# Kernel optimization log

Measured on AMD Instinct MI355X. Metric: run time of the kernel, lower is better.

The kernel has to match this reference:

```python
"""Hybrid bidirectional encoder trunk (DEPTH=2 interleaved layers), applied to two request groups with the same weights.

Layer i: h = RMSNorm(x); z = h @ w_in[i] (one combined input projection) whose columns are partitioned into
  [token-mixer group (3*MIX_WIDTH) | memory cross-attention queries (XATTN_WIDTH) | SiLU gate (BRANCH_WIDTH)].
  token mixer (i mod 2):
    0: gated short convolution  B * conv3_centred(C * u)   (depthwise, width 3, bidirectional)
    1: 2-D neighbourhood attention over the (ROWS, GRID_W) token grid, min(8, ROWS) x 16 clamped window,
       learned per-head bias over the 2-D offset
  memory branch: 4-head cross-attention into RMSNorm(mem) (256 memory tokens)
  y = concat(mixer_out, memory_out) * silu(gate); x = x + y @ w_out[i].
Final RMSNorm.
Inputs:  x_prompt (BATCH, SEQ, D_MODEL), x_sample (DEC_BATCH, DEC_SEQ, D_MODEL),
         mem_prompt (BATCH, N_MEM, D_MODEL), mem_sample (DEC_BATCH, N_MEM, D_MODEL), weights.
Outputs: (y_prompt (BATCH, SEQ, D_MODEL), y_sample (DEC_BATCH, DEC_SEQ, D_MODEL)).
"""
import jax, jax.numpy as jnp
from jax import lax
import numpy as np

D_MODEL = 1024
BATCH = 4
SEQ = 8192
DEPTH = 2
DEC_BATCH = 1
DEC_SEQ = 16384

GRID_W = 64
N_MEM = 256
MIX_WIDTH = 3 * D_MODEL // 2
XATTN_WIDTH = D_MODEL // 2
BRANCH_WIDTH = MIX_WIDTH + XATTN_WIDTH
IN_WIDTH = 3 * MIX_WIDTH + XATTN_WIDTH + BRANCH_WIDTH
NA_HEAD_DIM = 64
NA_HEADS = MIX_WIDTH // NA_HEAD_DIM
XATTN_HEADS = 4
XATTN_HEAD_DIM = XATTN_WIDTH // XATTN_HEADS
CONV_WIDTH = 3
NA_WIN_H = 8
NA_WIN_W = 16
NA_QBLOCK_W = 16
NA_KBLOCK_W = NA_QBLOCK_W + NA_WIN_W
N_CONV_LAYERS = (DEPTH + 1) // 2
N_NA_LAYERS = DEPTH // 2
RMS_EPS = 1e-6
NEG_INF = -1e30


def rms_norm(x, w):
    x32 = x.astype(jnp.float32)
    y = x32 * lax.rsqrt(jnp.mean(x32 * x32, axis=-1, keepdims=True) + RMS_EPS)
    return (y * w.astype(jnp.float32)).astype(x.dtype)


def short_conv_mixer(b_gate, c_gate, u, conv_w, conv_b):
    seq = u.shape[1]
    half = CONV_WIDTH // 2
    v = jnp.pad(c_gate * u, ((0, 0), (half, half), (0, 0)))
    conv = sum(v[:, j:j + seq] * conv_w[j] for j in range(CONV_WIDTH)) + conv_b
    return b_gate * conv


def _na_column_tables():
    n_cb = GRID_W // NA_QBLOCK_W
    qcol = np.arange(GRID_W).reshape(n_cb, NA_QBLOCK_W)
    kstart = np.clip(np.arange(n_cb) * NA_QBLOCK_W - NA_WIN_W // 2, 0, GRID_W - NA_KBLOCK_W)
    kcol = kstart[:, None] + np.arange(NA_KBLOCK_W)[None, :]
    cstart = np.clip(qcol - NA_WIN_W // 2, 0, GRID_W - NA_WIN_W)
    rel = kcol[:, None, :] - cstart[:, :, None]
    valid = (rel >= 0) & (rel < NA_WIN_W)
    dx = np.clip(kcol[:, None, :] - qcol[:, :, None] + NA_WIN_W - 1, 0, 2 * NA_WIN_W - 2)
    return kcol.astype(np.int32), valid, dx.astype(np.int32)


def neighborhood_attention(q, k, v, rpb):
    bsz, seq = q.shape[0], q.shape[1]
    rows = seq // GRID_W
    win_h = min(NA_WIN_H, rows)
    n_cb = GRID_W // NA_QBLOCK_W
    kcol_np, valid_np, dx_np = _na_column_tables()
    kcol = jnp.asarray(kcol_np)
    mask = jnp.asarray(valid_np)[:, :, None, :]
    dx = jnp.asarray(dx_np)
    scale = NA_HEAD_DIM ** -0.5
    kg = k.reshape(bsz, rows, GRID_W, NA_HEADS, NA_HEAD_DIM)
    vg = v.reshape(bsz, rows, GRID_W, NA_HEADS, NA_HEAD_DIM)
    q_rows = jnp.moveaxis(q.reshape(bsz, rows, GRID_W, NA_HEADS, NA_HEAD_DIM), 1, 0)
    q_rows = q_rows.reshape(rows, bsz, n_cb, NA_QBLOCK_W, NA_HEADS, NA_HEAD_DIM)

    def one_row(args):
        r, q_r = args
        r0 = jnp.clip(r - win_h // 2, 0, rows - win_h)
        k_r = lax.dynamic_slice_in_dim(kg, r0, win_h, axis=1)
        v_r = lax.dynamic_slice_in_dim(vg, r0, win_h, axis=1)
        k_b = k_r[:, :, kcol]
        v_b = v_r[:, :, kcol]
        s = jnp.einsum('bnihd,banjhd->bhniaj', q_r, k_b).astype(jnp.float32) * scale
        dy = r0 + jnp.arange(win_h) - r + NA_WIN_H - 1
        bias = rpb[:, dy[:, None, None, None], dx[None]]
        s = s + jnp.transpose(bias, (0, 2, 3, 1, 4)).astype(jnp.float32)
        s = jnp.where(mask, s, NEG_INF)
        p = jax.nn.softmax(s.reshape(s.shape[:4] + (-1,)), axis=-1).reshape(s.shape)
        o = jnp.einsum('bhniaj,banjhd->bnihd', p.astype(v_b.dtype), v_b)
        return o.reshape(bsz, GRID_W, NA_HEADS, NA_HEAD_DIM)

    out = lax.map(one_row, (jnp.arange(rows), q_rows))
    return jnp.moveaxis(out, 0, 1).reshape(bsz, seq, NA_HEADS * NA_HEAD_DIM)


def memory_attention(q, mem_k, mem_v):
    bsz, seq = q.shape[0], q.shape[1]
    s = jnp.einsum('bshd,bmhd->bhsm', q, mem_k).astype(jnp.float32) * (XATTN_HEAD_DIM ** -0.5)
    p = jax.nn.softmax(s, axis=-1)
    o = jnp.einsum('bhsm,bmhd->bshd', p.astype(mem_v.dtype), mem_v)
    return o.reshape(bsz, seq, XATTN_WIDTH)


def _trunk(x, mem, norm_w, w_in, w_out, mem_norm_w, w_mem_kv, conv_w, conv_b, na_rpb, final_norm_w):
    bsz, seq, _ = x.shape
    splits = [MIX_WIDTH, 2 * MIX_WIDTH, 3 * MIX_WIDTH, 3 * MIX_WIDTH + XATTN_WIDTH]
    for i in range(DEPTH):
        h = rms_norm(x, norm_w[i])
        z = h @ w_in[i]
        p0, p1, p2, q_mem, gate = jnp.split(z, splits, axis=-1)
        if i % 2 == 0:
            mix = short_conv_mixer(p0, p1, p2, conv_w[i // 2], conv_b[i // 2])
        else:
            hs = (bsz, seq, NA_HEADS, NA_HEAD_DIM)
            mix = neighborhood_attention(p0.reshape(hs), p1.reshape(hs), p2.reshape(hs), na_rpb[i // 2])
        mkv = rms_norm(mem, mem_norm_w[i]) @ w_mem_kv[i]
        mk, mv = jnp.split(mkv, 2, axis=-1)
        ms = (mem.shape[0], mem.shape[1], XATTN_HEADS, XATTN_HEAD_DIM)
        xo = memory_attention(q_mem.reshape(bsz, seq, XATTN_HEADS, XATTN_HEAD_DIM), mk.reshape(ms), mv.reshape(ms))
        y = jnp.concatenate([mix, xo], axis=-1) * jax.nn.silu(gate)
        x = x + y @ w_out[i]
    return rms_norm(x, final_norm_w)


def setup_inputs(seed: int = 0) -> dict:
    key = jax.random.key(seed)
    ks = jax.random.split(key, 13)
    f32 = jnp.float32

    def nrm(k, shape, s):
        return jax.random.normal(k, shape, f32) * s

    return {
        'x_prompt': nrm(ks[0], (BATCH, SEQ, D_MODEL), 1.0),
        'x_sample': nrm(ks[1], (DEC_BATCH, DEC_SEQ, D_MODEL), 1.0),
        'mem_prompt': nrm(ks[2], (BATCH, N_MEM, D_MODEL), 1.0),
        'mem_sample': nrm(ks[3], (DEC_BATCH, N_MEM, D_MODEL), 1.0),
        'norm_w': 1.0 + nrm(ks[4], (DEPTH, D_MODEL), 0.02),
        'w_in': nrm(ks[5], (DEPTH, D_MODEL, IN_WIDTH), D_MODEL ** -0.5),
        'w_out': nrm(ks[6], (DEPTH, BRANCH_WIDTH, D_MODEL), BRANCH_WIDTH ** -0.5),
        'mem_norm_w': 1.0 + nrm(ks[7], (DEPTH, D_MODEL), 0.02),
        'w_mem_kv': nrm(ks[8], (DEPTH, D_MODEL, 2 * XATTN_WIDTH), D_MODEL ** -0.5),
        'conv_w': nrm(ks[9], (N_CONV_LAYERS, CONV_WIDTH, MIX_WIDTH), CONV_WIDTH ** -0.5),
        'conv_b': nrm(ks[10], (N_CONV_LAYERS, MIX_WIDTH), 0.02),
        'na_rpb': nrm(ks[11], (N_NA_LAYERS, NA_HEADS, 2 * NA_WIN_H - 1, 2 * NA_WIN_W - 1), 0.1),
        'final_norm_w': 1.0 + nrm(ks[12], (D_MODEL,), 0.02),
    }


def reference(x_prompt, x_sample, mem_prompt, mem_sample, norm_w, w_in, w_out, mem_norm_w, w_mem_kv,
              conv_w, conv_b, na_rpb, final_norm_w):
    y_prompt = _trunk(x_prompt, mem_prompt, norm_w, w_in, w_out, mem_norm_w, w_mem_kv,
                      conv_w, conv_b, na_rpb, final_norm_w)
    y_sample = _trunk(x_sample, mem_sample, norm_w, w_in, w_out, mem_norm_w, w_mem_kv,
                      conv_w, conv_b, na_rpb, final_norm_w)
    return (y_prompt, y_sample)
```

## Files before the change

kernel.hip:

```cpp
#include <hip/hip_runtime.h>
#include <cstdio>
#include <cstdint>
namespace pg8 {
#define PG8_LAS __attribute__((address_space(3)))
typedef unsigned short bf16_t;
typedef short bf16x8 __attribute__((ext_vector_type(8)));
typedef float f32x4 __attribute__((ext_vector_type(4)));
typedef unsigned u32x4 __attribute__((ext_vector_type(4)));
constexpr int BM = 256, BK = 64, HALF = 128, HTB = HALF * BK * 2  , STAGE_BYTES = 8 * HTB, NXCD = 8, WGM = 8;

__host__ __device__ __forceinline__ int lds_byte(int r, int c) { const int st = (r >> 4) * 2 + (c >> 5), rr = r & 15, cc = c & 31, ob = rr * 64 + cc * 2; return st * 1024 + (ob ^ (((ob >> 9) & 1) << 5)); }
__host__ __device__ __forceinline__ void stage_rc(int b, int& R, int& C) { const int st = b / 1024, sb = b % 1024, swz = sb ^ (((sb >> 9) & 1) << 5); R = (st >> 1) * 16 + swz / 64; C = (st & 1) * 32 + (swz % 64) / 2; }
__host__ __device__ __forceinline__ int perm32(int rho) { const int n = rho >> 4, i = rho & 15; return 8 * (i >> 2) + 4 * n + (i & 3); }

struct Unit { int pm, pn; };
struct Gemm { const bf16_t* A; const bf16_t* Bt; int M, N, K; };

struct StaticOrder {
    int nM, nN, nwg, G, c;
    __host__ __device__ void init(int M, int N, int G_, int c_) { nM = M / BM; nN = N / BM; nwg = nM * nN; G = G_; c = c_; }
    __host__ __device__ bool next(int i, Unit& u) const {
        const long L = (long)i * G + c; if (L >= nwg) return false;
        int wgid = (int)L; { const int q = nwg / NXCD, r = nwg % NXCD, xcd = wgid % NXCD, off = wgid / NXCD; wgid = (xcd < r ? xcd * (q + 1) : r * (q + 1) + (xcd - r) * q) + off; }
        const int nig = WGM * nN, gid = wgid / nig, fm = gid * WGM, gsz = (nM - fm) < WGM ? (nM - fm) : WGM;
// ... 40 lines not shown
    }
};
struct EpiResF32 {
    static constexpr bool PERM = false, AFTER_DRAIN = false;
    const float* base; float* out; int ldc;
    __device__ __forceinline__ void operator()(const f32x4 (&acc)[2][2][4][2], const Unit& u, int wr, int wc, int fr, int fq) const {
        const int row0 = u.pm * BM + wr * 64 + fr, col0 = u.pn * BM + wc * 32 + 4 * fq;
#pragma unroll
        for (int ai = 0; ai < 2; ++ai)
#pragma unroll
            for (int m = 0; m < 4; ++m) { const size_t off = (size_t)(row0 + ai * HALF + m * 16) * ldc + col0;
#pragma unroll
                for (int bj = 0; bj < 2; ++bj)
#pragma unroll
                    for (int n = 0; n < 2; ++n) { const f32x4 bs = *(const f32x4*)(base + off + bj * HALF + n * 16); *(f32x4*)(out + off + bj * HALF + n * 16) = bs + acc[ai][bj][m][n]; }
                if (m & 1) asm volatile("" ::: "memory"); }
    }
};
template <class Epi, class Sched, bool ALIGN_EPI = false, bool SP2 = false>
__device__ __forceinline__ void gemm_phase(PG8_LAS unsigned char* lds, const Gemm g, const Sched& S, const Epi& E, const int tid) {
    const int wid = __builtin_amdgcn_readfirstlane(tid >> 6), lane = tid & 63, wr = wid >> 2, wc = wid & 3, fr = lane & 15, fq = lane >> 4;
    const int K = g.K, nt = K / BK;
    unsigned voffA[2], voffB[2];
#pragma unroll
    for (int i = 0; i < 2; ++i) { int R, C; stage_rc(tid * 16 + i * 8192, R, C); const int Rb = Epi::PERM ? ((R & ~31) + perm32(R & 31)) : R;
        voffA[i] = (unsigned)(R * K + C) * 2u; voffB[i] = (unsigned)(Rb * K + C) * 2u; }
    const size_t kstep = (size_t)(BK * 2);
    const size_t hstep = (size_t)HALF * K * 2;
    const size_t tstep = 2 * hstep;
    const unsigned ldsw = (unsigned)wid * 1024u;
// ... 109 lines not shown
#endif
constexpr int NWAVES = 8;
constexpr int DM = 1024, INW = 7168, BRW = 2048, MIXW = 1536, XW = 512;
constexpr int TOK = 49152, CH = 16384, NCH = 3;
constexpr int MEMROWS = 1280;
constexpr int NAH = 24, XH = 4;
constexpr int ZQ = 0, ZK = 1536, ZV = 3072, ZQM = 4608, ZG = 5120;
constexpr float RMS_EPS = 1e-6f;
constexpr size_t MiB = 1u << 20;
constexpr size_t WS_CTL = 0, CTL_ZERO_BYTES = 1 * MiB;
constexpr size_t WS_W1T = 2 * MiB;
constexpr size_t WS_W2T = 30 * MiB;
constexpr size_t WS_WKVT = 38 * MiB;
constexpr size_t WS_MEMN = 42 * MiB;
constexpr size_t WS_MKV = 47 * MiB;
constexpr size_t WS_HB = 52 * MiB;
constexpr size_t WS_Y = 148 * MiB;
constexpr size_t WS_Z = 212 * MiB;
constexpr size_t WS_KIMG = 436 * MiB;
constexpr size_t WS_VTIMG = 439 * MiB;
constexpr size_t WS_END = 442 * MiB;
constexpr int CW_BAR = 4096;
constexpr int RING_OFF = 0, RING_BYTES = 131072;
constexpr int LDSCTL_OFF = RING_BYTES, MISC_OFF = LDSCTL_OFF + 320;
constexpr int LDS_BYTES = 163840;
constexpr int PH_PREP = 0, PH_MKV = 1, PH_IMG = 2, PH_L0 = 3, PH_PER_LAYER = 10, NPHASE = 23;

#define GAS __attribute__((address_space(1)))
#define LAS __attribute__((address_space(3)))
typedef unsigned short bf16;
typedef unsigned v4u __attribute__((ext_vector_type(4)));
typedef float f32x4 __attribute__((ext_vector_type(4)));
typedef GAS unsigned gu32;
#define RLX_AGENT __ATOMIC_RELAXED, __HIP_MEMORY_SCOPE_AGENT
#define LDS_WAIT() asm volatile("s_waitcnt lgkmcnt(0)" ::: "memory")
__device__ __forceinline__ unsigned f2bf(float f) { unsigned u = __builtin_bit_cast(unsigned, f); return (u + 0x7fffu + ((u >> 16) & 1u)) >> 16; }
__device__ __forceinline__ unsigned pk2(float lo, float hi) { return f2bf(lo) | (f2bf(hi) << 16); }
__device__ __forceinline__ float bf2f(unsigned short b) { return __uint_as_float((unsigned)b << 16); }
__device__ __forceinline__ float bflo(unsigned w) { return __uint_as_float(w << 16); }
__device__ __forceinline__ float bfhi(unsigned w) { return __uint_as_float(w & 0xffff0000u); }
__device__ __forceinline__ float silu(float g) { return g / (1.0f + __expf(-g)); }
// ... 67 lines not shown
            const unsigned og = xb_add(&bar[XB_TOP], 1u);
            const unsigned tg = og / nx;
            if (og + 1u == (tg + 1u) * nx) xb_add(&bar[XB_TOPGEN], 1u);
            else XB_SPIN(xb_ld(&bar[XB_TOPGEN]) == tg, bar);
            __builtin_amdgcn_fence(__ATOMIC_ACQUIRE, "agent");
            xb_add(&bar[XB_XGEN(b.x)], 1u);
            asm volatile("s_waitcnt vmcnt(0)" ::: "memory");
        } else {
            XB_SPIN(xb_ld(&bar[XB_XGEN(b.x)]) == gen, bar);
            __builtin_amdgcn_fence(__ATOMIC_ACQUIRE, "agent");
            asm volatile("s_waitcnt vmcnt(0)" ::: "memory");
        }
    }
    __syncthreads();
}
__device__ __forceinline__ void transpose_item(const float* W, int K, int N, bf16* WT, LAS float* scr, int item, int lane) {
    const int nblk = N / 32, kb = item / nblk, nb = item % nblk, k0 = 64 * kb, n0 = 32 * nb;
#pragma unroll 8
    for (int i = 0; i < 32; ++i) { const int kk = 2 * i + (lane >> 5); scr[kk * 33 + (lane & 31)] = W[(size_t)(k0 + kk) * N + n0 + (lane & 31)]; }
    LDS_WAIT(); asm volatile("" ::: "memory");
    const int c = lane & 7;
#pragma unroll
    for (int j = 0; j < 4; ++j) { const int n = (lane >> 3) + 8 * j; const LAS float* s = scr + (8 * c) * 33 + n;
        v4u o; o.x = pk2(s[0 * 33], s[1 * 33]); o.y = pk2(s[2 * 33], s[3 * 33]); o.z = pk2(s[4 * 33], s[5 * 33]); o.w = pk2(s[6 * 33], s[7 * 33]);
        *(GAS v4u*)(WT + (size_t)(n0 + n) * K + k0 + 8 * c) = o; }
    LDS_WAIT(); asm volatile("" ::: "memory");
}
__device__ __forceinline__ void rms_row_to_bf16(const float* xrow, const float* w, bf16* orow, int lane) {
    const GAS f32x4* xr = (const GAS f32x4*)xrow + lane; const GAS f32x4* wr = (const GAS f32x4*)w + lane;
    f32x4 v[4]; float s = 0.f;
#pragma unroll
    for (int j = 0; j < 4; ++j) { v[j] = xr[64 * j]; s += (v[j].x * v[j].x + v[j].y * v[j].y) + (v[j].z * v[j].z + v[j].w * v[j].w); }
    const float rstd = 1.f / sqrtf(wave_sum(s) * (1.f / DM) + RMS_EPS);
    GAS unsigned long long* o8 = (GAS unsigned long long*)orow + lane;
// ... 5 lines not shown
    const GAS f32x4* xr = (const GAS f32x4*)xrow + lane; const GAS f32x4* wr = (const GAS f32x4*)w + lane;
    f32x4 v[4]; float s = 0.f;
#pragma unroll
    for (int j = 0; j < 4; ++j) { v[j] = xr[64 * j]; s += (v[j].x * v[j].x + v[j].y * v[j].y) + (v[j].z * v[j].z + v[j].w * v[j].w); }
    const float rstd = 1.f / sqrtf(wave_sum(s) * (1.f / DM) + RMS_EPS);
    GAS f32x4* o = (GAS f32x4*)orow + lane;
#pragma unroll
    for (int j = 0; j < 4; ++j) { const f32x4 ww = wr[64 * j]; o[64 * j] = (v[j] * rstd) * ww; }
}

struct Ptrs {
    const float *xp, *xs, *memp, *mems, *norm_w, *w_in, *w_out, *mem_norm_w, *w_mem_kv, *conv_w, *conv_b, *na_rpb, *final_norm_w;
    float* out;
    bf16 *W1T, *W2T, *WKVT, *MEMN, *MKV, *HB, *Y, *Z;
    unsigned char *KIMG, *VTIMG;
};

__device__ __forceinline__ void phase_prep(const Ptrs& P, LAS unsigned char* lds, int gw, int NGW, int wave, int lane) {
    LAS float* scr = (LAS float*)(lds + RING_OFF + wave * 16384);
    constexpr int I_W1 = (DM / 64) * (INW / 32), I_W2 = (BRW / 64) * (DM / 32), I_KV = (DM / 64) * (DM / 32);
    constexpr int NITEMS = 2 * (I_W1 + I_W2 + I_KV);
    for (int it = gw; it < NITEMS; it += NGW) {
        int r = it;
        if (r < 2 * I_W1) { const int l = r / I_W1; transpose_item(P.w_in + (size_t)l * DM * INW, DM, INW, P.W1T + (size_t)l * INW * DM, scr, r % I_W1, lane); continue; } r -= 2 * I_W1;
        if (r < 2 * I_W2) { const int l = r / I_W2; transpose_item(P.w_out + (size_t)l * BRW * DM, BRW, DM, P.W2T + (size_t)l * DM * BRW, scr, r % I_W2, lane); continue; } r -= 2 * I_W2;
        { const int l = r / I_KV; transpose_item(P.w_mem_kv + (size_t)l * DM * DM, DM, DM, P.WKVT + (size_t)l * DM * DM, scr, r % I_KV, lane); }
    }
    for (int m = gw; m < 2 * MEMROWS; m += NGW) { const int l = m / MEMROWS, r = m % MEMROWS;
        const float* src = (r < 1024) ? P.memp + (size_t)r * DM : P.mems + (size_t)(r - 1024) * DM;
        rms_row_to_bf16(src, P.mem_norm_w + l * DM, P.MEMN + (size_t)m * DM, lane); }
    for (int m = gw; m < TOK; m += NGW) { const float* src = (m < 32768) ? P.xp + (size_t)m * DM : P.xs + (size_t)(m - 32768) * DM;
        rms_row_to_bf16(src, P.norm_w, P.HB + (size_t)m * DM, lane); }
}

__device__ __forceinline__ void phase_conv(const Ptrs& P, int chunk, int gt, int NGT) {
    const int seqlen = (chunk == 2) ? 16384 : 8192;
    const bf16* z = P.Z; bf16* y = P.Y;
    for (int it = gt; it < CH * (MIXW / 8); it += NGT) {
        const int tl = it / (MIXW / 8), cg = it % (MIXW / 8), ch = cg * 8;
        const int ts = tl % seqlen; const bool hp = ts > 0, hn = ts < seqlen - 1;
        const bf16* zr = z + (size_t)tl * INW + ch;
// ... 96 lines not shown
#pragma unroll
        for (int u = 0; u < 4; ++u) { pe[u] = __expf(lg[u] - mx); sm += pe[u]; }
        const float inv = 1.f / wave_sum(sm);
        float o0 = 0.f, o1 = 0.f;
#pragma unroll
        for (int u = 0; u < 4; ++u)
            for (int kl = 0; kl < 64; ++kl) {
                const float p = __shfl(pe[u], kl) * inv;
                const unsigned vv = *(const GAS unsigned*)(vb + (size_t)(kl + 64 * u) * DM + 2 * lane);
                o0 += p * bflo(vv); o1 += p * bfhi(vv);
            }
        const unsigned gg = *(const GAS unsigned*)(z + (size_t)tl * INW + ZG + MIXW + h * 128 + 2 * lane);
        *(GAS unsigned*)(y + (size_t)tl * BRW + MIXW + h * 128 + 2 * lane) = pk2(o0 * silu(bflo(gg)), o1 * silu(bfhi(gg)));
    }
}
namespace xa {
typedef short bf16x8 __attribute__((ext_vector_type(8)));
typedef float f32x16 __attribute__((ext_vector_type(16)));
typedef float f32x2_t __attribute__((ext_vector_type(2))); typedef __bf16 bf16x2_t __attribute__((ext_vector_type(2)));
typedef unsigned u32x4 __attribute__((ext_vector_type(4)));
__device__ __forceinline__ int crow(int r, int h) { return (r & 3) + 8 * (r >> 2) + 4 * h; }
__device__ __forceinline__ unsigned cvtpk(float lo, float hi) { f32x2_t v = {lo, hi}; bf16x2_t b = __builtin_convertvector(v, bf16x2_t); return __builtin_bit_cast(unsigned, b); }
__device__ __forceinline__ int pos2key16(int p) { return 8 * ((p & 7) >> 2) + 4 * (p >> 3) + (p & 3); }
constexpr int XSCR_OFF = RING_BYTES + 1024;
constexpr float C2 = 0.08838834764831845f * 1.4426950408889634f;

__device__ __forceinline__ void xattn_unit(LAS unsigned char* lds, const bf16* z, bf16* y, int row0, int h, const unsigned char* kimg, const unsigned char* vtimg, int tid) {
    const int lane = tid & 63, wid = __builtin_amdgcn_readfirstlane(tid >> 6), r32 = lane & 31, hh = lane >> 5;
    { const unsigned char* src = (wid < 4 ? kimg : vtimg - 65536) + (size_t)wid * 16384 + lane * 16;
#pragma unroll
      for (int i = 0; i < 16; ++i) __builtin_amdgcn_global_load_lds((const GAS unsigned*)(src + i * 1024), (LAS unsigned*)(lds + wid * 16384 + i * 1024), 16, 0, 0); }
    bf16x8 qf[8];
    { const bf16* qp = z + (size_t)(row0 + wid * 32 + r32) * INW + ZQM + h * 128 + hh * 8;
#pragma unroll
      for (int ks = 0; ks < 8; ++ks) qf[ks] = *(const GAS bf16x8*)(qp + ks * 16); }
    asm volatile("s_waitcnt vmcnt(0)" ::: "memory");
    __syncthreads();
    f32x16 s[8];
#pragma unroll
    for (int kb = 0; kb < 8; ++kb) {
        const int key = kb * 32 + r32;
        f32x16 acc;
#pragma unroll
        for (int i = 0; i < 16; ++i) acc[i] = 0.f;
#pragma unroll
        for (int ks = 0; ks < 8; ++ks) {
            const bf16x8 a = *(const LAS bf16x8*)(lds + key * 256 + (((2 * ks + hh) ^ (key & 15)) << 4));
            acc = __builtin_amdgcn_mfma_f32_32x32x16_bf16(a, qf[ks], acc, 0, 0, 0);
// ... 39 lines not shown
    if (hh == 0) lsc[r32] = lsum;
    asm volatile("s_waitcnt lgkmcnt(0)" ::: "memory");
    LAS bf16* stg = (LAS bf16*)(lds + wid * 8192);
#pragma unroll
    for (int r = 0; r < 16; ++r) {
        const int q = crow(r, hh); const float rl = 1.0f / lsc[q];
#pragma unroll
        for (int db = 0; db < 4; ++db) stg[q * 128 + db * 32 + r32] = (bf16)f2bf(o[db][r] * rl);
    }
    asm volatile("s_waitcnt lgkmcnt(0)" ::: "memory");
#pragma unroll
    for (int i = 0; i < 8; ++i) {
        const int idx = i * 64 + lane, row = idx >> 4, ch = idx & 15;
        const u32x4 ov = *(const LAS u32x4*)(stg + row * 128 + ch * 8);
        const size_t grow = (size_t)(row0 + wid * 32 + row);
        const u32x4 gv = *(const GAS u32x4*)(z + grow * INW + ZG + MIXW + h * 128 + ch * 8);
        u32x4 w;
#pragma unroll
        for (int j = 0; j < 4; ++j) w[j] = pk2(bflo(ov[j]) * silu(bflo(gv[j])), bfhi(ov[j]) * silu(bfhi(gv[j])));
        *(GAS u32x4*)(y + grow * BRW + MIXW + h * 128 + ch * 8) = w;
    }
    __syncthreads();
}
}

__device__ __forceinline__ void phase_img(const bf16* MKV, unsigned char* KIMG, unsigned char* VTIMG, int gt, int NGT) {
    for (int it = gt; it < 40 * 4096; it += NGT) {
        const int img = it >> 12, key = (it >> 4) & 255, c = it & 15, ls = img >> 2, h = img & 3;
        const v4u v = *(const GAS v4u*)(MKV + ((size_t)ls * 256 + key) * DM + h * 128 + c * 8);
        *(GAS v4u*)(KIMG + (size_t)img * 65536 + key * 256 + ((c ^ (key & 15)) << 4)) = v;
    }
    for (int it = gt; it < 40 * 4096; it += NGT) {
        const int img = it >> 12, d = (it >> 5) & 127, c = it & 31, ls = img >> 2, h = img & 3;
        const bf16* vsrc = MKV + (size_t)ls * 256 * DM + 512 + h * 128 + d;
        unsigned short e[8];
// ... 105 lines not shown
    }
    __syncthreads();
}
}
struct Args { const float* in[13]; float* out; unsigned char* ws; int ph_lo, ph_hi; };
__global__ void __launch_bounds__(NWAVES * 64, 2) fwd_kernel(Args args) {
    extern __shared__ __attribute__((aligned(16))) unsigned char lds_raw[];
    LAS unsigned char* lds = (LAS unsigned char*)lds_raw;
    volatile LAS unsigned* MISC = (volatile LAS unsigned*)(lds + MISC_OFF);
#define KARG(off) karg64<(off)>()
#define LOAD_PTRS() Ptrs P; do { unsigned char* ws_ = (unsigned char*)(GAS unsigned char*)KARG(112); \
    P.xp = (const float*)(const GAS float*)KARG(0); P.xs = (const float*)(const GAS float*)KARG(8); P.memp = (const float*)(const GAS float*)KARG(16); P.mems = (const float*)(const GAS float*)KARG(24); P.norm_w = (const float*)(const GAS float*)KARG(32); \
    P.w_in = (const float*)(const GAS float*)KARG(40); P.w_out = (const float*)(const GAS float*)KARG(48); P.mem_norm_w = (const float*)(const GAS float*)KARG(56); P.w_mem_kv = (const float*)(const GAS float*)KARG(64); P.conv_w = (const float*)(const GAS float*)KARG(72); \
    P.conv_b = (const float*)(const GAS float*)KARG(80); P.na_rpb = (const float*)(const GAS float*)KARG(88); P.final_norm_w = (const float*)(const GAS float*)KARG(96); P.out = (float*)(GAS float*)KARG(104); \
    P.W1T = (bf16*)(ws_ + WS_W1T); P.W2T = (bf16*)(ws_ + WS_W2T); P.WKVT = (bf16*)(ws_ + WS_WKVT); P.MEMN = (bf16*)(ws_ + WS_MEMN); P.MKV = (bf16*)(ws_ + WS_MKV); \
    P.HB = (bf16*)(ws_ + WS_HB); P.Y = (bf16*)(ws_ + WS_Y); P.Z = (bf16*)(ws_ + WS_Z); P.KIMG = ws_ + WS_KIMG; P.VTIMG = ws_ + WS_VTIMG; } while (0)
    for (int u = threadIdx.x; u < (LDS_BYTES - LDSCTL_OFF) / 4; u += NWAVES * 64) ((LAS unsigned*)(lds + LDSCTL_OFF))[u] = 0u;
    __syncthreads();
    const int lo = args.ph_lo, hi = args.ph_hi;
    if (hi - lo > 1) (void)xcd_barrier_post((unsigned*)((gu32*)((GAS unsigned char*)KARG(112) + WS_CTL) + CW_BAR), MISC + 8);

    for (int ph = lo; ph < hi; ++ph) {
        int tid = threadIdx.x; asm volatile("" : "+v"(tid));
        int bx = blockIdx.x; asm volatile("" : "+s"(bx));
        int G = gridDim.x; asm volatile("" : "+s"(G));
        const int lane = tid & 63, wave = __builtin_amdgcn_readfirstlane(tid >> 6);
        const int vcu = (G % 8 == 0) ? (bx % 8) * (G / 8) + bx / 8 : bx;
        const int gw = vcu * NWAVES + wave, NGW = G * NWAVES;
        const int gt = vcu * (NWAVES * 64) + tid, NGT = G * NWAVES * 64;
        LOAD_PTRS();
        if (ph == PH_PREP) {
            phase_prep(P, lds, gw, NGW, wave, lane);
        } else if (ph == PH_MKV) {
            for (int l = 0; l < 2; ++l) {
                pg8::Gemm g{P.MEMN + (size_t)l * MEMROWS * DM, P.WKVT + (size_t)l * DM * DM, MEMROWS, DM, DM};
                pg8::StaticOrder S; S.init(MEMROWS, DM, G, (bx + 128 * l) % G);
                pg8::EpiBf16<0> E{P.MKV + (size_t)l * MEMROWS * DM, DM, nullptr, 0, 0, 1.f};
                pg8::gemm_phase<pg8::EpiBf16<0>, pg8::StaticOrder, true, true>(lds + RING_OFF, g, S, E, tid);
            }
        } else if (ph == PH_IMG) {
            phase_img(P.MKV, P.KIMG, P.VTIMG, gt, NGT);
        } else {
            const int q = ph - PH_L0, layer = q / PH_PER_LAYER, r = q % PH_PER_LAYER;
            if (r == 9) {
                if (layer == 0) { for (int m = gw; m < TOK; m += NGW) rms_row_to_bf16(P.out + (size_t)m * DM, P.norm_w + DM, P.HB + (size_t)m * DM, lane); }
                else { for (int m = gw; m < TOK; m += NGW) rms_row_to_f32(P.out + (size_t)m * DM, P.final_norm_w, P.out + (size_t)m * DM, lane); }
            } else {
                const int chunk = r / 3, kind = r % 3;
                if (kind == 0) {
                    pg8::Gemm g{P.HB + (size_t)chunk * CH * DM, P.W1T + (size_t)layer * INW * DM, CH, INW, DM};
                    pg8::StaticOrder S; S.init(CH, INW, G, bx);
                    pg8::EpiBf16<0> E{P.Z, INW, nullptr, 0, 0, 1.f};
                    pg8::gemm_phase<pg8::EpiBf16<0>, pg8::StaticOrder, true, true>(lds + RING_OFF, g, S, E, tid);
                } else if (kind == 1) {
                    if (layer == 0) phase_conv(P, chunk, gt, NGT);
                    else {
                        const int seqlen = (chunk == 2) ? 16384 : 8192, rows = seqlen / 64, bps = rows / 8;
                        for (int u = vcu; u < 32 * NAH * 4; u += G) {
                            const int cb = u & 3, h = (u >> 2) % NAH, b32 = (u >> 2) / NAH;
                            na::na_unit(lds, P.Z, P.Y, P.na_rpb + h * 465, (b32 / bps) * seqlen, rows, b32 % bps, cb, h, tid);
                        }
                    }
                    for (int u = vcu; u < (CH / 256) * XH; u += G) {
                        const int pm = u >> 2, h = u & 3, grow = chunk * CH + pm * 256, seq = (grow < 32768) ? (grow >> 13) : 4, img = (layer * 5 + seq) * 4 + h;
                        xa::xattn_unit(lds, P.Z, P.Y, pm * 256, h, P.KIMG + (size_t)img * 65536, P.VTIMG + (size_t)img * 65536, tid);
                    }
                } else {
                    const float* base = (layer == 0) ? ((chunk < 2) ? P.xp + (size_t)chunk * CH * DM : P.xs) : P.out + (size_t)chunk * CH * DM;
                    pg8::Gemm g{P.Y, P.W2T + (size_t)layer * DM * BRW, CH, DM, BRW};
                    pg8::StaticOrder S; S.init(CH, DM, G, bx);
                    pg8::EpiResF32 E{base, P.out + (size_t)chunk * CH * DM, DM};
                    pg8::gemm_phase<pg8::EpiResF32, pg8::StaticOrder, true, true>(lds + RING_OFF, g, S, E, tid);
                }
            }
        }
        if (ph + 1 < hi) { XcdBarrier bar; bar.bar = (unsigned*)((gu32*)((GAS unsigned char*)KARG(112) + WS_CTL) + CW_BAR); bar.x = xb_xcc_id(); bar.st = MISC + 8; xcd_barrier(bar); }
    }
}

extern "C" void kernel_launch(void* const* d_in, const int* in_sizes, int n_in, void* d_out, int out_size, void* d_ws, size_t ws_size, hipStream_t stream) {
    static int grid = 0;
    if (grid == 0) {
        if (n_in != 13 || out_size != TOK * DM || ws_size < WS_END) { fprintf(stderr, "kernel_launch: unexpected shapes (n_in %d out %d ws %zu)\n", n_in, out_size, ws_size); grid = -1; return; }
        int dev = 0, cus = 0, per_cu = 0;
        if (hipGetDevice(&dev) != hipSuccess || hipDeviceGetAttribute(&cus, hipDeviceAttributeMultiprocessorCount, dev) != hipSuccess) { grid = -1; return; }
        if (hipFuncSetAttribute((const void*)fwd_kernel, hipFuncAttributeMaxDynamicSharedMemorySize, LDS_BYTES) != hipSuccess) { fprintf(stderr, "kernel_launch: hipFuncSetAttribute failed\n"); grid = -1; return; }
        if (hipOccupancyMaxActiveBlocksPerMultiprocessor(&per_cu, (const void*)fwd_kernel, NWAVES * 64, LDS_BYTES) != hipSuccess || per_cu < 1) { fprintf(stderr, "kernel_launch: occupancy query says %d\n", per_cu); per_cu = 1; }
        (void)hipGetLastError();
        grid = cus;
    }
    if (grid < 0) return;
    (void)hipMemsetAsync((char*)d_ws + WS_CTL, 0, CTL_ZERO_BYTES, stream);
    Args a{};
    for (int i = 0; i < 13; ++i) a.in[i] = (const float*)d_in[i];
    a.out = (float*)d_out; a.ws = (unsigned char*)d_ws;
#if MK_ONE_LAUNCH
    a.ph_lo = 0; a.ph_hi = NPHASE;
    hipLaunchKernelGGL(fwd_kernel, dim3(grid), dim3(NWAVES * 64), LDS_BYTES, stream, a);
#else
    for (int ph = 0; ph < NPHASE; ++ph) { a.ph_lo = ph; a.ph_hi = ph + 1;
        hipLaunchKernelGGL(fwd_kernel, dim3(grid), dim3(NWAVES * 64), LDS_BYTES, stream, a); }
#endif
}
```

Before: 2.814 ms.

## Fuse layer-0 short conv and gating into input-projection GEMM epilogue

Layer 0's input GEMM now covers all tokens in one phase. The w_in columns are permuted during weight prep so each output tile holds matching B, C, u and gate channels, and the epilogue computes the depthwise conv across rows with DPP lane rotations and LDS halo exchange, then writes the gated mixer output directly. Values at tile edges are saved to an edge buffer and fixed up in a small pass. Queries and gates for cross-attention go to a compact buffer, and the output GEMM runs once over all tokens with a split residual base. The aim is to avoid materialising the full Z tensor and the separate conv pass, and to cut phase count and barriers. In exchange it adds a more complex epilogue with extra barriers and needs extra workspace.

Result: faster. 2.562 ms (-8.9%).

```diff
diff --git a/kernel.hip b/kernel.hip
--- a/kernel.hip
+++ b/kernel.hip
@@ -78,6 +78,103 @@
                 for (int bj = 0; bj < 2; ++bj)
 #pragma unroll
                     for (int n = 0; n < 2; ++n) { const f32x4 bs = *(const f32x4*)(base + off + bj * HALF + n * 16); *(f32x4*)(out + off + bj * HALF + n * 16) = bs + acc[ai][bj][m][n]; }
+                if (m & 1) asm volatile("" ::: "memory"); }
+    }
+};
+__host__ __device__ __forceinline__ int origcol0(int np) {
+    const int tile = np >> 8, c = np & 255;
+    if (tile < 24) { const int bj = c >> 7, wc = (c >> 5) & 3, n = (c >> 4) & 1, q = 2 * bj + n; const int qoff = (q == 0) ? 0 : (q == 1) ? 1536 : (q == 2) ? 3072 : 5120; return qoff + 64 * tile + 16 * wc + (c & 15); }
+    const int zc = 256 * (tile - 24) + (c & ~31) + perm32(c & 31);
+    return zc < 512 ? 4608 + zc : 6656 + (zc - 512);
+}
+template <int CTRL> __device__ __forceinline__ float dpp_f(float v) { return __builtin_bit_cast(float, __builtin_amdgcn_update_dpp(0, __builtin_bit_cast(int, v), CTRL, 0xf, 0xf, false)); }
+__device__ __forceinline__ f32x4 ror1(f32x4 v) { return (f32x4){dpp_f<0x121>(v[0]), dpp_f<0x121>(v[1]), dpp_f<0x121>(v[2]), dpp_f<0x121>(v[3])}; }
+__device__ __forceinline__ f32x4 ror15(f32x4 v) { return (f32x4){dpp_f<0x12f>(v[0]), dpp_f<0x12f>(v[1]), dpp_f<0x12f>(v[2]), dpp_f<0x12f>(v[3])}; }
+__device__ __forceinline__ float silu_f(float g) { return g * __builtin_amdgcn_rcpf(1.0f + __builtin_amdgcn_exp2f(-1.4426950408889634f * g)); }
+constexpr int EDGE_TILE_FLOATS = 2 * 3 * 1536;
+struct EpiConv {
+    static constexpr bool PERM = false, AFTER_DRAIN = false;
+    bf16_t* Y; bf16_t* ZX; float* EDGE; const float* cw; const float* cb; PG8_LAS unsigned char* xl;
+    __device__ __forceinline__ void operator()(const f32x4 (&acc)[2][2][4][2], const Unit& u, int wr, int wc, int fr, int fq) const {
+        if (u.pn >= 24) {
+            const int row0 = u.pm * BM + wr * 64 + fr, col0 = (u.pn - 24) * BM + wc * 32 + 8 * fq;
+#pragma unroll
+            for (int ai = 0; ai < 2; ++ai)
+#pragma unroll
+                for (int m = 0; m < 4; ++m) { bf16_t* rowp = ZX + (size_t)(row0 + ai * HALF + m * 16) * 1024 + col0;
+#pragma unroll
+                    for (int bj = 0; bj < 2; ++bj) { const f32x4 v0 = acc[ai][bj][m][0], v1 = acc[ai][bj][m][1];
+                        u32x4 w; w.x = cvt_pk_bf16(v0[0], v0[1]); w.y = cvt_pk_bf16(v0[2], v0[3]); w.z = cvt_pk_bf16(v1[0], v1[1]); w.w = cvt_pk_bf16(v1[2], v1[3]);
+                        *(u32x4*)(rowp + bj * HALF) = w; } }
+            return;
+        }
+        const int lane = fq * 16 + fr, wid = wr * 4 + wc, chl = 16 * wc + 4 * fq, ch0 = 64 * u.pn + chl;
+        const f32x4 w0 = *(const f32x4*)(cw + ch0), w1 = *(const f32x4*)(cw + 1536 + ch0), w2 = *(const f32x4*)(cw + 3072 + ch0), bb = *(const f32x4*)(cb + ch0);
+        PG8_LAS float* xb = (PG8_LAS float*)(xl + 16384);
+        f32x4 v[2][4];
+#pragma unroll
+        for (int ai = 0; ai < 2; ++ai) {
+#pragma unroll
+            for (int m = 0; m < 4; ++m) v[ai][m] = acc[ai][0][m][1] * acc[ai][1][m][0];
+            const int blk = 2 * ai + wr;
+            if (fr == 0) *(PG8_LAS f32x4*)(xb + (blk * 2 + 0) * 64 + chl) = v[ai][0];
+            if (fr == 15) *(PG8_LAS f32x4*)(xb + (blk * 2 + 1) * 64 + chl) = v[ai][3];
+        }
+        asm volatile("s_waitcnt lgkmcnt(0)" ::: "memory"); __builtin_amdgcn_s_barrier(); asm volatile("" ::: "memory");
+        const f32x4 zero4 = (f32x4){0.f, 0.f, 0.f, 0.f};
+#pragma unroll
+        for (int ai = 0; ai < 2; ++ai) {
+            const int blk = 2 * ai + wr;
+            f32x4 vprev = zero4, vnext = zero4;
+            if (blk > 0) vprev = *(const PG8_LAS f32x4*)(xb + ((blk - 1) * 2 + 1) * 64 + chl);
+            if (blk < 3) vnext = *(const PG8_LAS f32x4*)(xb + ((blk + 1) * 2 + 0) * 64 + chl);
+#pragma unroll
+            for (int m = 0; m < 4; ++m) {
+                const f32x4 vc = v[ai][m];
+                const f32x4 upa = ror1(vc), upb = (m > 0) ? ror1(v[ai][m > 0 ? m - 1 : 0]) : vprev;
+                const f32x4 dna = ror15(vc), dnb = (m < 3) ? ror15(v[ai][m < 3 ? m + 1 : 3]) : vnext;
+                const f32x4 up = (fr > 0) ? upa : upb, dn = (fr < 15) ? dna : dnb;
+                const f32x4 conv = w0 * up + w1 * vc + w2 * dn + bb;
+                const f32x4 p0 = acc[ai][0][m][0], gt = acc[ai][1][m][1];
+                f32x4 pg, yv;
+#pragma unroll
+                for (int e = 0; e < 4; ++e) { pg[e] = p0[e] * silu_f(gt[e]); yv[e] = pg[e] * conv[e]; }
+                if ((blk == 0 && m == 0 && fr == 0) || (blk == 3 && m == 3 && fr == 15)) {
+                    float* eb = EDGE + (size_t)u.pm * EDGE_TILE_FLOATS + (blk == 0 ? 0 : 3 * 1536) + ch0;
+                    *(f32x4*)(eb) = pg; *(f32x4*)(eb + 1536) = vc; *(f32x4*)(eb + 3072) = yv;
+                }
+                const int row = wr * 64 + m * 16 + fr;
+                typedef unsigned u32x2 __attribute__((ext_vector_type(2)));
+                u32x2 pk; pk.x = cvt_pk_bf16(yv[0], yv[1]); pk.y = cvt_pk_bf16(yv[2], yv[3]);
+                *(PG8_LAS u32x2*)(xl + row * 128 + (((chl >> 2) ^ (row & 15)) << 3)) = pk;
+            }
+            asm volatile("s_waitcnt lgkmcnt(0)" ::: "memory"); __builtin_amdgcn_s_barrier(); asm volatile("" ::: "memory");
+#pragma unroll
+            for (int i = 0; i < 2; ++i) {
+                const int idx = i * 512 + wid * 64 + lane, row = idx >> 3, c8 = idx & 7;
+                u32x4 ov = *(const PG8_LAS u32x4*)(xl + row * 128 + (((2 * c8) ^ (row & 14)) << 3));
+                if (row & 1) ov = (u32x4){ov.z, ov.w, ov.x, ov.y};
+                *(u32x4*)(Y + (size_t)(u.pm * BM + ai * HALF + row) * 2048 + 64 * u.pn + c8 * 8) = ov;
+            }
+            if (ai == 0) { asm volatile("s_waitcnt lgkmcnt(0)" ::: "memory"); __builtin_amdgcn_s_barrier(); asm volatile("" ::: "memory"); }
+        }
+    }
+};
+struct EpiRes2 {
+    static constexpr bool PERM = false, AFTER_DRAIN = false;
+    const float* b0; const float* b1; float* out; int split_pm;
+    __device__ __forceinline__ void operator()(const f32x4 (&acc)[2][2][4][2], const Unit& u, int wr, int wc, int fr, int fq) const {
+        const int row0 = u.pm * BM + wr * 64 + fr, col0 = u.pn * BM + wc * 32 + 4 * fq;
+        const float* bsel = (u.pm < split_pm) ? b0 + (size_t)row0 * 1024 : b1 + (size_t)(row0 - split_pm * BM) * 1024;
+        float* osel = out + (size_t)row0 * 1024;
+#pragma unroll
+        for (int ai = 0; ai < 2; ++ai)
+#pragma unroll
+            for (int m = 0; m < 4; ++m) { const size_t off = (size_t)(ai * HALF + m * 16) * 1024 + col0;
+#pragma unroll
+                for (int bj = 0; bj < 2; ++bj)
+#pragma unroll
+                    for (int n = 0; n < 2; ++n) { const f32x4 bs = *(const f32x4*)(bsel + off + bj * HALF + n * 16); *(f32x4*)(osel + off + bj * HALF + n * 16) = bs + acc[ai][bj][m][n]; }
                 if (m & 1) asm volatile("" ::: "memory"); }
     }
 };
@@ -217,17 +314,19 @@
 constexpr size_t WS_WKVT = 38 * MiB;
 constexpr size_t WS_MEMN = 42 * MiB;
 constexpr size_t WS_MKV = 47 * MiB;
-constexpr size_t WS_HB = 52 * MiB;
-constexpr size_t WS_Y = 148 * MiB;
-constexpr size_t WS_Z = 212 * MiB;
-constexpr size_t WS_KIMG = 436 * MiB;
-constexpr size_t WS_VTIMG = 439 * MiB;
-constexpr size_t WS_END = 442 * MiB;
+constexpr size_t WS_KIMG = 52 * MiB;
+constexpr size_t WS_VTIMG = 55 * MiB;
+constexpr size_t WS_EDGE = 58 * MiB;
+constexpr size_t WS_HB = 66 * MiB;
+constexpr size_t WS_A = 162 * MiB;
+constexpr size_t WS_YF = WS_A, WS_ZX = WS_A + 192 * MiB, WS_Z = WS_A, WS_Y = WS_A + 224 * MiB;
+constexpr size_t WS_END = 450 * MiB;
 constexpr int CW_BAR = 4096;
 constexpr int RING_OFF = 0, RING_BYTES = 131072;
 constexpr int LDSCTL_OFF = RING_BYTES, MISC_OFF = LDSCTL_OFF + 320;
 constexpr int LDS_BYTES = 163840;
-constexpr int PH_PREP = 0, PH_MKV = 1, PH_IMG = 2, PH_L0 = 3, PH_PER_LAYER = 10, NPHASE = 23;
+constexpr int PH_PREP = 0, PH_MKV = 1, PH_IMG = 2, PH_G1_0 = 3, PH_MIX_0 = 4, PH_G2_0 = 5, PH_NORM_0 = 6, PH_L1 = 7, PH_NORM_1 = 16, NPHASE = 17;
+constexpr int XL_OFF = RING_BYTES + 1024;
 
 #define GAS __attribute__((address_space(1)))
 #define LAS __attribute__((address_space(3)))
@@ -325,10 +424,11 @@
     }
     __syncthreads();
 }
-__device__ __forceinline__ void transpose_item(const float* W, int K, int N, bf16* WT, LAS float* scr, int item, int lane) {
+template <bool MAP0> __device__ __forceinline__ void transpose_item(const float* W, int K, int N, bf16* WT, LAS float* scr, int item, int lane) {
     const int nblk = N / 32, kb = item / nblk, nb = item % nblk, k0 = 64 * kb, n0 = 32 * nb;
+    const int csrc = MAP0 ? pg8::origcol0(n0 + (lane & 31)) : n0 + (lane & 31);
 #pragma unroll 8
-    for (int i = 0; i < 32; ++i) { const int kk = 2 * i + (lane >> 5); scr[kk * 33 + (lane & 31)] = W[(size_t)(k0 + kk) * N + n0 + (lane & 31)]; }
+    for (int i = 0; i < 32; ++i) { const int kk = 2 * i + (lane >> 5); scr[kk * 33 + (lane & 31)] = W[(size_t)(k0 + kk) * N + csrc]; }
     LDS_WAIT(); asm volatile("" ::: "memory");
     const int c = lane & 7;
 #pragma unroll
@@ -364,6 +464,7 @@
     float* out;
     bf16 *W1T, *W2T, *WKVT, *MEMN, *MKV, *HB, *Y, *Z;
     unsigned char *KIMG, *VTIMG;
+    bf16 *YF, *ZX; float* EDGE;
 };
 
 __device__ __forceinline__ void phase_prep(const Ptrs& P, LAS unsigned char* lds, int gw, int NGW, int wave, int lane) {
@@ -372,9 +473,10 @@
     constexpr int NITEMS = 2 * (I_W1 + I_W2 + I_KV);
     for (int it = gw; it < NITEMS; it += NGW) {
         int r = it;
-        if (r < 2 * I_W1) { const int l = r / I_W1; transpose_item(P.w_in + (size_t)l * DM * INW, DM, INW, P.W1T + (size_t)l * INW * DM, scr, r % I_W1, lane); continue; } r -= 2 * I_W1;
-        if (r < 2 * I_W2) { const int l = r / I_W2; transpose_item(P.w_out + (size_t)l * BRW * DM, BRW, DM, P.W2T + (size_t)l * DM * BRW, scr, r % I_W2, lane); continue; } r -= 2 * I_W2;
-        { const int l = r / I_KV; transpose_item(P.w_mem_kv + (size_t)l * DM * DM, DM, DM, P.WKVT + (size_t)l * DM * DM, scr, r % I_KV, lane); }
+        if (r < I_W1) { transpose_item<true>(P.w_in, DM, INW, P.W1T, scr, r, lane); continue; } r -= I_W1;
+        if (r < I_W1) { transpose_item<false>(P.w_in + (size_t)DM * INW, DM, INW, P.W1T + (size_t)INW * DM, scr, r, lane); continue; } r -= I_W1;
+        if (r < 2 * I_W2) { const int l = r / I_W2; transpose_item<false>(P.w_out + (size_t)l * BRW * DM, BRW, DM, P.W2T + (size_t)l * DM * BRW, scr, r % I_W2, lane); continue; } r -= 2 * I_W2;
+        { const int l = r / I_KV; transpose_item<false>(P.w_mem_kv + (size_t)l * DM * DM, DM, DM, P.WKVT + (size_t)l * DM * DM, scr, r % I_KV, lane); }
     }
     for (int m = gw; m < 2 * MEMROWS; m += NGW) { const int l = m / MEMROWS, r = m % MEMROWS;
         const float* src = (r < 1024) ? P.memp + (size_t)r * DM : P.mems + (size_t)(r - 1024) * DM;
@@ -501,6 +603,24 @@
         *(GAS unsigned*)(y + (size_t)tl * BRW + MIXW + h * 128 + 2 * lane) = pk2(o0 * silu(bflo(gg)), o1 * silu(bfhi(gg)));
     }
 }
+
+__device__ __forceinline__ void phase_edgefix(const Ptrs& P, int gt, int NGT) {
+    for (int it = gt; it < 192 * 2 * (MIXW / 4); it += NGT) {
+        const int c4 = it % (MIXW / 4), tw = it / (MIXW / 4), which = tw & 1, pm = tw >> 1, ch = c4 * 4;
+        const int t = pm * 256 + (which ? 255 : 0), tn = which ? t + 1 : t - 1;
+        const bool has = which ? (tn < TOK && !((tn % 8192 == 0) && tn <= 32768)) : !((t % 8192 == 0) && t <= 32768);
+        const float* eb = P.EDGE + (size_t)pm * pg8::EDGE_TILE_FLOATS + (which ? 3 * MIXW : 0) + ch;
+        const f32x4 pg = *(const GAS f32x4*)(eb), yp = *(const GAS f32x4*)(eb + 2 * MIXW);
+        f32x4 y = yp;
+        if (has) { const int pn_ = which ? pm + 1 : pm - 1;
+            const f32x4 vn = *(const GAS f32x4*)(P.EDGE + (size_t)pn_ * pg8::EDGE_TILE_FLOATS + (which ? 0 : 3 * MIXW) + MIXW + ch);
+            const f32x4 w = *(const GAS f32x4*)(P.conv_w + (which ? 2 * MIXW : 0) + ch);
+            y = yp + pg * w * vn; }
+        typedef unsigned u32x2 __attribute__((ext_vector_type(2)));
+        u32x2 o; o.x = pk2(y[0], y[1]); o.y = pk2(y[2], y[3]);
+        *(GAS u32x2*)(P.YF + (size_t)t * BRW + ch) = o;
+    }
+}
 namespace xa {
 typedef short bf16x8 __attribute__((ext_vector_type(8)));
 typedef float f32x16 __attribute__((ext_vector_type(16)));
@@ -512,13 +632,13 @@
 constexpr int XSCR_OFF = RING_BYTES + 1024;
 constexpr float C2 = 0.08838834764831845f * 1.4426950408889634f;
 
-__device__ __forceinline__ void xattn_unit(LAS unsigned char* lds, const bf16* z, bf16* y, int row0, int h, const unsigned char* kimg, const unsigned char* vtimg, int tid) {
+__device__ __forceinline__ void xattn_unit(LAS unsigned char* lds, const bf16* qsrc, int qld, const bf16* gsrc, int gld, bf16* yd, int yld, int row0, const unsigned char* kimg, const unsigned char* vtimg, int tid) {
     const int lane = tid & 63, wid = __builtin_amdgcn_readfirstlane(tid >> 6), r32 = lane & 31, hh = lane >> 5;
     { const unsigned char* src = (wid < 4 ? kimg : vtimg - 65536) + (size_t)wid * 16384 + lane * 16;
 #pragma unroll
       for (int i = 0; i < 16; ++i) __builtin_amdgcn_global_load_lds((const GAS unsigned*)(src + i * 1024), (LAS unsigned*)(lds + wid * 16384 + i * 1024), 16, 0, 0); }
     bf16x8 qf[8];
-    { const bf16* qp = z + (size_t)(row0 + wid * 32 + r32) * INW + ZQM + h * 128 + hh * 8;
+    { const bf16* qp = qsrc + (size_t)(row0 + wid * 32 + r32) * qld + hh * 8;
 #pragma unroll
       for (int ks = 0; ks < 8; ++ks) qf[ks] = *(const GAS bf16x8*)(qp + ks * 16); }
     asm volatile("s_waitcnt vmcnt(0)" ::: "memory");
@@ -588,11 +708,11 @@
         const int idx = i * 64 + lane, row = idx >> 4, ch = idx & 15;
         const u32x4 ov = *(const LAS u32x4*)(stg + row * 128 + ch * 8);
         const size_t grow = (size_t)(row0 + wid * 32 + row);
-        const u32x4 gv = *(const GAS u32x4*)(z + grow * INW + ZG + MIXW + h * 128 + ch * 8);
+        const u32x4 gv = *(const GAS u32x4*)(gsrc + grow * gld + ch * 8);
         u32x4 w;
 #pragma unroll
         for (int j = 0; j < 4; ++j) w[j] = pk2(bflo(ov[j]) * silu(bflo(gv[j])), bfhi(ov[j]) * silu(bfhi(gv[j])));
-        *(GAS u32x4*)(y + grow * BRW + MIXW + h * 128 + ch * 8) = w;
+        *(GAS u32x4*)(yd + grow * yld + ch * 8) = w;
     }
     __syncthreads();
 }
@@ -728,7 +848,7 @@
     P.w_in = (const float*)(const GAS float*)KARG(40); P.w_out = (const float*)(const GAS float*)KARG(48); P.mem_norm_w = (const float*)(const GAS float*)KARG(56); P.w_mem_kv = (const float*)(const GAS float*)KARG(64); P.conv_w = (const float*)(const GAS float*)KARG(72); \
     P.conv_b = (const float*)(const GAS float*)KARG(80); P.na_rpb = (const float*)(const GAS float*)KARG(88); P.final_norm_w = (const float*)(const GAS float*)KARG(96); P.out = (float*)(GAS float*)KARG(104); \
     P.W1T = (bf16*)(ws_ + WS_W1T); P.W2T = (bf16*)(ws_ + WS_W2T); P.WKVT = (bf16*)(ws_ + WS_WKVT); P.MEMN = (bf16*)(ws_ + WS_MEMN); P.MKV = (bf16*)(ws_ + WS_MKV); \
-    P.HB = (bf16*)(ws_ + WS_HB); P.Y = (bf16*)(ws_ + WS_Y); P.Z = (bf16*)(ws_ + WS_Z); P.KIMG = ws_ + WS_KIMG; P.VTIMG = ws_ + WS_VTIMG; } while (0)
+    P.HB = (bf16*)(ws_ + WS_HB); P.Y = (bf16*)(ws_ + WS_Y); P.Z = (bf16*)(ws_ + WS_Z); P.KIMG = ws_ + WS_KIMG; P.VTIMG = ws_ + WS_VTIMG; P.YF = (bf16*)(ws_ + WS_YF); P.ZX = (bf16*)(ws_ + WS_ZX); P.EDGE = (float*)(ws_ + WS_EDGE); } while (0)
     for (int u = threadIdx.x; u < (LDS_BYTES - LDSCTL_OFF) / 4; u += NWAVES * 64) ((LAS unsigned*)(lds + LDSCTL_OFF))[u] = 0u;
     __syncthreads();
     const int lo = args.ph_lo, hi = args.ph_hi;
@@ -754,38 +874,48 @@
             }
         } else if (ph == PH_IMG) {
             phase_img(P.MKV, P.KIMG, P.VTIMG, gt, NGT);
+        } else if (ph == PH_G1_0) {
+            pg8::Gemm g{P.HB, P.W1T, TOK, INW, DM};
+            pg8::StaticOrder S; S.init(TOK, INW, G, bx);
+            pg8::EpiConv E{P.YF, P.ZX, P.EDGE, P.conv_w, P.conv_b, lds + XL_OFF};
+            pg8::gemm_phase<pg8::EpiConv, pg8::StaticOrder, true, true>(lds + RING_OFF, g, S, E, tid);
+        } else if (ph == PH_MIX_0) {
+            phase_edgefix(P, gt, NGT);
+            for (int u = vcu; u < (TOK / 256) * XH; u += G) {
+                const int pm = u >> 2, h = u & 3, grow = pm * 256, seq = (grow < 32768) ? (grow >> 13) : 4, img = seq * 4 + h;
+                xa::xattn_unit(lds, P.ZX + h * 128, 1024, P.ZX + 512 + h * 128, 1024, P.YF + MIXW + h * 128, BRW, grow, P.KIMG + (size_t)img * 65536, P.VTIMG + (size_t)img * 65536, tid);
+            }
+        } else if (ph == PH_G2_0) {
+            pg8::Gemm g{P.YF, P.W2T, TOK, DM, BRW};
+            pg8::StaticOrder S; S.init(TOK, DM, G, bx);
+            pg8::EpiRes2 E{P.xp, P.xs, P.out, 128};
+            pg8::gemm_phase<pg8::EpiRes2, pg8::StaticOrder, true, true>(lds + RING_OFF, g, S, E, tid);
+        } else if (ph == PH_NORM_0) {
+            for (int m = gw; m < TOK; m += NGW) rms_row_to_bf16(P.out + (size_t)m * DM, P.norm_w + DM, P.HB + (size_t)m * DM, lane);
+        } else if (ph == PH_NORM_1) {
+            for (int m = gw; m < TOK; m += NGW) rms_row_to_f32(P.out + (size_t)m * DM, P.final_norm_w, P.out + (size_t)m * DM, lane);
         } else {
-            const int q = ph - PH_L0, layer = q / PH_PER_LAYER, r = q % PH_PER_LAYER;
-            if (r == 9) {
-                if (layer == 0) { for (int m = gw; m < TOK; m += NGW) rms_row_to_bf16(P.out + (size_t)m * DM, P.norm_w + DM, P.HB + (size_t)m * DM, lane); }
-                else { for (int m = gw; m < TOK; m += NGW) rms_row_to_f32(P.out + (size_t)m * DM, P.final_norm_w, P.out + (size_t)m * DM, lane); }
+            const int r = ph - PH_L1, chunk = r / 3, kind = r % 3;
+            if (kind == 0) {
+                pg8::Gemm g{P.HB + (size_t)chunk * CH * DM, P.W1T + (size_t)INW * DM, CH, INW, DM};
+                pg8::StaticOrder S; S.init(CH, INW, G, bx);
+                pg8::EpiBf16<0> E{P.Z, INW, nullptr, 0, 0, 1.f};
+                pg8::gemm_phase<pg8::EpiBf16<0>, pg8::StaticOrder, true, true>(lds + RING_OFF, g, S, E, tid);
+            } else if (kind == 1) {
+                const int seqlen = (chunk == 2) ? 16384 : 8192, rows = seqlen / 64, bps = rows / 8;
+                for (int u = vcu; u < 32 * NAH * 4; u += G) {
+                    const int cb = u & 3, h = (u >> 2) % NAH, b32 = (u >> 2) / NAH;
+                    na::na_unit(lds, P.Z, P.Y, P.na_rpb + h * 465, (b32 / bps) * seqlen, rows, b32 % bps, cb, h, tid);
+                }
+                for (int u = vcu; u < (CH / 256) * XH; u += G) {
+                    const int pm = u >> 2, h = u & 3, grow = chunk * CH + pm * 256, seq = (grow < 32768) ? (grow >> 13) : 4, img = (5 + seq) * 4 + h;
+                    xa::xattn_unit(lds, P.Z + ZQM + h * 128, INW, P.Z + ZG + MIXW + h * 128, INW, P.Y + MIXW + h * 128, BRW, pm * 256, P.KIMG + (size_t)img * 65536, P.VTIMG + (size_t)img * 65536, tid);
+                }
             } else {
-                const int chunk = r / 3, kind = r % 3;
-                if (kind == 0) {
-                    pg8::Gemm g{P.HB + (size_t)chunk * CH * DM, P.W1T + (size_t)layer * INW * DM, CH, INW, DM};
-                    pg8::StaticOrder S; S.init(CH, INW, G, bx);
-                    pg8::EpiBf16<0> E{P.Z, INW, nullptr, 0, 0, 1.f};
-                    pg8::gemm_phase<pg8::EpiBf16<0>, pg8::StaticOrder, true, true>(lds + RING_OFF, g, S, E, tid);
-                } else if (kind == 1) {
-                    if (layer == 0) phase_conv(P, chunk, gt, NGT);
-                    else {
-                        const int seqlen = (chunk == 2) ? 16384 : 8192, rows = seqlen / 64, bps = rows / 8;
-                        for (int u = vcu; u < 32 * NAH * 4; u += G) {
-                            const int cb = u & 3, h = (u >> 2) % NAH, b32 = (u >> 2) / NAH;
-                            na::na_unit(lds, P.Z, P.Y, P.na_rpb + h * 465, (b32 / bps) * seqlen, rows, b32 % bps, cb, h, tid);
-                        }
-                    }
-                    for (int u = vcu; u < (CH / 256) * XH; u += G) {
-                        const int pm = u >> 2, h = u & 3, grow = chunk * CH + pm * 256, seq = (grow < 32768) ? (grow >> 13) : 4, img = (layer * 5 + seq) * 4 + h;
-                        xa::xattn_unit(lds, P.Z, P.Y, pm * 256, h, P.KIMG + (size_t)img * 65536, P.VTIMG + (size_t)img * 65536, tid);
-                    }
-                } else {
-                    const float* base = (layer == 0) ? ((chunk < 2) ? P.xp + (size_t)chunk * CH * DM : P.xs) : P.out + (size_t)chunk * CH * DM;
-                    pg8::Gemm g{P.Y, P.W2T + (size_t)layer * DM * BRW, CH, DM, BRW};
-                    pg8::StaticOrder S; S.init(CH, DM, G, bx);
-                    pg8::EpiResF32 E{base, P.out + (size_t)chunk * CH * DM, DM};
-                    pg8::gemm_phase<pg8::EpiResF32, pg8::StaticOrder, true, true>(lds + RING_OFF, g, S, E, tid);
-                }
+                pg8::Gemm g{P.Y, P.W2T + (size_t)DM * BRW, CH, DM, BRW};
+                pg8::StaticOrder S; S.init(CH, DM, G, bx);
+                pg8::EpiResF32 E{P.out + (size_t)chunk * CH * DM, P.out + (size_t)chunk * CH * DM, DM};
+                pg8::gemm_phase<pg8::EpiResF32, pg8::StaticOrder, true, true>(lds + RING_OFF, g, S, E, tid);
             }
         }
         if (ph + 1 < hi) { XcdBarrier bar; bar.bar = (unsigned*)((gu32*)((GAS unsigned char*)KARG(112) + WS_CTL) + CW_BAR); bar.x = xb_xcc_id(); bar.st = MISC + 8; xcd_barrier(bar); }
@@ -808,7 +938,19 @@
     Args a{};
     for (int i = 0; i < 13; ++i) a.in[i] = (const float*)d_in[i];
     a.out = (float*)d_out; a.ws = (unsigned char*)d_ws;
-#if MK_ONE_LAUNCH
+#if defined(PROBE_MODE)
+    for (int ph = 0; ph < NPHASE; ++ph) {
+        int reps = 1; const int r = ph - PH_L1, kind = r % 3;
+        if (PROBE_MODE == 2 && ph == PH_G1_0) reps = PROBE_REPS;
+        if (PROBE_MODE == 3 && ph == PH_MIX_0) reps = PROBE_REPS;
+        if (PROBE_MODE == 4 && ph >= PH_L1 && ph < PH_NORM_1 && kind == 1) reps = PROBE_REPS;
+        if (PROBE_MODE == 5 && ph == PH_G2_0) reps = PROBE_REPS;
+        if (PROBE_MODE == 6 && (ph == PH_PREP || ph == PH_NORM_0)) reps = PROBE_REPS;
+        if (PROBE_MODE == 7 && (ph == PH_MKV || ph == PH_IMG)) reps = PROBE_REPS;
+        if (PROBE_MODE == 8 && ph >= PH_L1 && ph < PH_NORM_1 && kind == 0) reps = PROBE_REPS;
+        for (int i = 0; i < reps; ++i) { a.ph_lo = ph; a.ph_hi = ph + 1; hipLaunchKernelGGL(fwd_kernel, dim3(grid), dim3(NWAVES * 64), LDS_BYTES, stream, a); }
+    }
+#elif MK_ONE_LAUNCH
     a.ph_lo = 0; a.ph_hi = NPHASE;
     hipLaunchKernelGGL(fwd_kernel, dim3(grid), dim3(NWAVES * 64), LDS_BYTES, stream, a);
 #else
```
